# Optimization experiments

Measured on AMD Instinct MI355X. Metric: run time of the kernel, lower is better.

## Reference

```python
import math
import jax, jax.numpy as jnp
from jax import lax

D_MODEL = 1024
BATCH = 4
SEQ = 8192
DEPTH = 2
DEC_BATCH = 8
DEC_SEQ = 4096

N_AB = (DEPTH + 1) // 2
N_C = DEPTH // 2

CONV_WIDTH = D_MODEL // 2
CONV_KERNEL = 31
HYENA_WIDTH = D_MODEL // 2
HYENA_ORDER = 2
HYENA_IN = (HYENA_ORDER + 1) * HYENA_WIDTH
SHORT_KERNEL = 3
HYENA_EMB_DIM = 33
HYENA_FILTER_HIDDEN = 64
HYENA_DECAY_TARGET = 1e-2
HYENA_FAST_DECAY_PCT = 0.3
HYENA_SLOW_DECAY_PCT = 1.5
N_FILTER_CH = 2 * HYENA_ORDER * HYENA_WIDTH
AB_IN_WIDTH = 2 * CONV_WIDTH + HYENA_IN
N_HEADS = 16
N_KV_HEADS = 4
HEAD_DIM = 64
GROUP = N_HEADS // N_KV_HEADS
ROT_DIM = HEAD_DIM // 4
ROPE_THETA = 500000.0
WINDOW = 128
BLOCK = 128
QKV_WIDTH = (N_HEADS + 2 * N_KV_HEADS) * HEAD_DIM
D_FF = 4 * D_MODEL
NORM_EPS = 1e-5
LN_EPS = 1e-5
FILTER_EPS = 1e-6


def rms_norm(x, g):
    xf = x.astype(jnp.float32)
    y = xf * lax.rsqrt(jnp.mean(xf * xf, axis=-1, keepdims=True) + NORM_EPS)
    return (y * g.astype(jnp.float32)).astype(x.dtype)


def layer_norm(x, g, b):
    xf = x.astype(jnp.float32)
    mu = jnp.mean(xf, axis=-1, keepdims=True)
    var = jnp.mean(jnp.square(xf - mu), axis=-1, keepdims=True)
    y = (xf - mu) * lax.rsqrt(var + LN_EPS)
    return (y * g.astype(jnp.float32) + b.astype(jnp.float32)).astype(x.dtype)


def depthwise_conv(x, w, b):
    k, c = w.shape
    pad = k // 2
    y = lax.conv_general_dilated(
        x, w[:, None, :].astype(x.dtype), window_strides=(1,), padding=[(pad, pad)],
        dimension_numbers=('NWC', 'WIO', 'NWC'), feature_group_count=c)
    return y + b.astype(x.dtype)


def conformer_conv(u, w_dw, b_dw, ln_g, ln_b):
    a, gate = jnp.split(u, 2, axis=-1)
    h = a * jax.nn.sigmoid(gate)
    h = depthwise_conv(h, w_dw, b_dw)
    h = layer_norm(h, ln_g, ln_b)
    return jax.nn.silu(h)


def hyena_filters(L, w1, b1, w2, b2, w3, b3, w4, freq, decay):
    f32 = jnp.float32
    t = jnp.linspace(0.0, 1.0, L, dtype=f32)[:, None]
    bands = (HYENA_EMB_DIM - 1) // 2
    w = 2.0 * math.pi * jnp.arange(L, dtype=f32) / L
    f = jnp.linspace(1e-4, bands - 1, bands, dtype=f32)
    fw = w[:, None] * f[None, :]
    z = jnp.concatenate([t, jnp.cos(fw), -jnp.sin(fw)], axis=-1)
    fr = freq.astype(f32)
    h = jnp.sin(fr[0] * (z @ w1.astype(f32) + b1.astype(f32)))
    h = jnp.sin(fr[1] * (h @ w2.astype(f32) + b2.astype(f32)))
    h = jnp.sin(fr[2] * (h @ w3.astype(f32) + b3.astype(f32)))
    h = h @ w4.astype(f32)
    h = h * jnp.exp(-t * jnp.abs(decay.astype(f32)))
    h = h.reshape(L, HYENA_ORDER, 2, HYENA_WIDTH)
    fwd, bwd = h[:, :, 0], h[:, :, 1]
    zero = jnp.zeros((1, HYENA_ORDER, HYENA_WIDTH), f32)
    k = jnp.concatenate([fwd, zero, bwd[:0:-1]], axis=0)
    k = k * lax.rsqrt(jnp.sum(k * k, axis=0, keepdims=True) + FILTER_EPS)
    return k


def hyena(u, short_w, short_b, w1, b1, w2, b2, w3, b3, w4, freq, decay, skip):
    L = u.shape[1]
    u = depthwise_conv(u, short_w, short_b)
    x1, x2, v = jnp.split(u, 3, axis=-1)
    k = hyena_filters(L, w1, b1, w2, b2, w3, b3, w4, freq, decay)
    k_f = jnp.fft.rfft(k, axis=0)
    sk = skip.astype(jnp.float32)
    z = v.astype(jnp.float32)
    for n, gate in enumerate((x1, x2)):
        zf = jnp.fft.rfft(z, n=2 * L, axis=1)
        y = jnp.fft.irfft(zf * k_f[None, :, n, :], n=2 * L, axis=1)[:, :L]
        z = gate.astype(jnp.float32) * (y + z * sk[n])
    return z.astype(u.dtype)


def ab_mixer(h, w_in, cv_dw_w, cv_dw_b, cv_ln_g, cv_ln_b, hy_short_w, hy_short_b,
             hy_w1, hy_b1, hy_w2, hy_b2, hy_w3, hy_b3, hy_w4, hy_freq, hy_decay, hy_skip, w_out):
    u = h @ w_in
    y_a = conformer_conv(u[..., :2 * CONV_WIDTH], cv_dw_w, cv_dw_b, cv_ln_g, cv_ln_b)
    y_b = hyena(u[..., 2 * CONV_WIDTH:], hy_short_w, hy_short_b, hy_w1, hy_b1, hy_w2, hy_b2,
                hy_w3, hy_b3, hy_w4, hy_freq, hy_decay, hy_skip)
    return jnp.concatenate([y_a, y_b], axis=-1) @ w_out


def rope_partial(x):
    L = x.shape[1]
    inv = ROPE_THETA ** (-(jnp.arange(0, ROT_DIM, 2, dtype=jnp.float32) / ROT_DIM))
    ang = jnp.arange(L, dtype=jnp.float32)[:, None] * inv[None, :]
    cos = jnp.cos(ang)[None, :, None, :]
    sin = jnp.sin(ang)[None, :, None, :]
    xr = x[..., :ROT_DIM].astype(jnp.float32)
    a, b = xr[..., :ROT_DIM // 2], xr[..., ROT_DIM // 2:]
    rot = jnp.concatenate([a * cos - b * sin, b * cos + a * sin], axis=-1)
    return jnp.concatenate([rot.astype(x.dtype), x[..., ROT_DIM:]], axis=-1)


def window_attention(h, w_qkv, sink, w_o):
    B, L, _ = h.shape
    nb = L // BLOCK
    qkv = h @ w_qkv
    q = qkv[..., :N_HEADS * HEAD_DIM].reshape(B, L, N_HEADS, HEAD_DIM)
    k = qkv[..., N_HEADS * HEAD_DIM:(N_HEADS + N_KV_HEADS) * HEAD_DIM].reshape(B, L, N_KV_HEADS, HEAD_DIM)
    v = qkv[..., (N_HEADS + N_KV_HEADS) * HEAD_DIM:].reshape(B, L, N_KV_HEADS, HEAD_DIM)
    q = rope_partial(q)
    k = rope_partial(k)
    qb = q.reshape(B, nb, BLOCK, N_KV_HEADS, GROUP, HEAD_DIM)
    padw = ((0, 0), (BLOCK, BLOCK), (0, 0), (0, 0))
    kp = jnp.pad(k, padw).reshape(B, nb + 2, BLOCK, N_KV_HEADS, HEAD_DIM)
    vp = jnp.pad(v, padw).reshape(B, nb + 2, BLOCK, N_KV_HEADS, HEAD_DIM)
    kb = jnp.concatenate([kp[:, :-2], kp[:, 1:-1], kp[:, 2:]], axis=2)
    vb = jnp.concatenate([vp[:, :-2], vp[:, 1:-1], vp[:, 2:]], axis=2)
    s = jnp.einsum('bnqkgd,bnskd->bnkgqs', qb, kb,
                   preferred_element_type=jnp.float32) * (HEAD_DIM ** -0.5)
    qpos = jnp.arange(nb)[:, None] * BLOCK + jnp.arange(BLOCK)[None, :]
    kpos = jnp.arange(nb)[:, None] * BLOCK - BLOCK + jnp.arange(3 * BLOCK)[None, :]
    rel = kpos[:, None, :] - qpos[:, :, None]
    valid = (jnp.abs(rel) <= WINDOW) & (kpos >= 0)[:, None, :] & (kpos < L)[:, None, :]
    s = jnp.where(valid[None, :, None, None], s, -jnp.inf)
    sink_b = sink.astype(jnp.float32).reshape(N_KV_HEADS, GROUP)[None, None, :, :, None]
    m = jnp.maximum(jnp.max(s, axis=-1), sink_b)
    p = jnp.exp(s - m[..., None])
    denom = jnp.sum(p, axis=-1) + jnp.exp(sink_b - m)
    p = (p / denom[..., None]).astype(vb.dtype)
    o = jnp.einsum('bnkgqs,bnskd->bnqkgd', p, vb)
    return o.reshape(B, L, N_HEADS * HEAD_DIM) @ w_o


def sq_relu_mlp(h, w_up, w_down):
    return jnp.square(jax.nn.relu(h @ w_up)) @ w_down


def trunk(x, norm_mix, norm_mlp, norm_final, ab_w_in, ab_w_out, cv_dw_w, cv_dw_b, cv_ln_g, cv_ln_b,
          hy_short_w, hy_short_b, hy_w1, hy_b1, hy_w2, hy_b2, hy_w3, hy_b3, hy_w4, hy_freq,
          hy_decay, hy_skip, at_w_qkv, at_sink, at_w_o, mlp_w_up, mlp_w_down):
    for i in range(DEPTH):
        j = i // 2
        hn = rms_norm(x, norm_mix[i])
        if i % 2 == 0:
            x = x + ab_mixer(hn, ab_w_in[j], cv_dw_w[j], cv_dw_b[j], cv_ln_g[j], cv_ln_b[j],
                             hy_short_w[j], hy_short_b[j], hy_w1[j], hy_b1[j], hy_w2[j], hy_b2[j],
                             hy_w3[j], hy_b3[j], hy_w4[j], hy_freq[j], hy_decay[j], hy_skip[j],
                             ab_w_out[j])
        else:
            x = x + window_attention(hn, at_w_qkv[j], at_sink[j], at_w_o[j])
        hn = rms_norm(x, norm_mlp[i])
        x = x + sq_relu_mlp(hn, mlp_w_up[i], mlp_w_down[i])
    return rms_norm(x, norm_final)


def setup_inputs(seed: int = 0) -> dict:
    key = jax.random.key(seed)
    ks = jax.random.split(key, 32)
    f32 = jnp.float32

    def nrm(k, shape, scale):
        return jax.random.normal(k, shape, f32) * scale

    max_decay = math.log(HYENA_DECAY_TARGET) / HYENA_FAST_DECAY_PCT
    min_decay = math.log(HYENA_DECAY_TARGET) / HYENA_SLOW_DECAY_PCT
    base = jnp.tile(jnp.linspace(min_decay, max_decay, HYENA_WIDTH, dtype=f32), 2 * HYENA_ORDER)
    FH = HYENA_FILTER_HIDDEN
    return {
        'x_prompt': nrm(ks[0], (BATCH, SEQ, D_MODEL), 1.0),
        'x_sample': nrm(ks[1], (DEC_BATCH, DEC_SEQ, D_MODEL), 1.0),
        'norm_mix': 1.0 + nrm(ks[2], (DEPTH, D_MODEL), 0.02),
        'norm_mlp': 1.0 + nrm(ks[3], (DEPTH, D_MODEL), 0.02),
        'norm_final': 1.0 + nrm(ks[4], (D_MODEL,), 0.02),
        'ab_w_in': nrm(ks[5], (N_AB, D_MODEL, AB_IN_WIDTH), D_MODEL ** -0.5),
        'ab_w_out': nrm(ks[6], (N_AB, D_MODEL, D_MODEL), D_MODEL ** -0.5),
        'cv_dw_w': nrm(ks[7], (N_AB, CONV_KERNEL, CONV_WIDTH), CONV_KERNEL ** -0.5),
        'cv_dw_b': nrm(ks[8], (N_AB, CONV_WIDTH), 0.02),
        'cv_ln_g': 1.0 + nrm(ks[9], (N_AB, CONV_WIDTH), 0.02),
        'cv_ln_b': nrm(ks[10], (N_AB, CONV_WIDTH), 0.02),
        'hy_short_w': nrm(ks[11], (N_AB, SHORT_KERNEL, HYENA_IN), SHORT_KERNEL ** -0.5),
        'hy_short_b': nrm(ks[12], (N_AB, HYENA_IN), 0.02),
        'hy_w1': nrm(ks[13], (N_AB, HYENA_EMB_DIM, FH), HYENA_EMB_DIM ** -0.5),
# ... rest of the reference not shown
```

## Files before the change

### kernel.hip

```cpp
#include <hip/hip_runtime.h>
#include <hip/hip_cooperative_groups.h>
#include <cstdio>
namespace cg = cooperative_groups;

#ifndef MK_MULTI
#define MK_MULTI 0
#endif

#define LAS __attribute__((address_space(3)))
#if defined(__HIP_DEVICE_COMPILE__)
#define LAUNDER(x) asm volatile("" : "+v"(x))
#else
#define LAUNDER(x)
#endif
typedef unsigned short bf16_t;
typedef short bf16x8 __attribute__((ext_vector_type(8)));
typedef short bf16x4 __attribute__((ext_vector_type(4)));
typedef float f32x4 __attribute__((ext_vector_type(4)));
typedef unsigned u32x4 __attribute__((ext_vector_type(4)));
typedef unsigned u32x2 __attribute__((ext_vector_type(2)));

constexpr int NT = 512;
constexpr int NTOK = 65536;
constexpr int DM = 1024;
constexpr int LDS_X_BYTES = (16384 + 1024) * 8;
constexpr int LDS_BYTES = LDS_X_BYTES + 2048;

constexpr size_t N_WIN = 2560ull * 1024, N_WSQ = 1024ull * 1024, N_WQKV = 1536ull * 1024, N_WFF = 4096ull * 1024;
constexpr size_t OFF_WIN = 0;
constexpr size_t OFF_WOUT = OFF_WIN + N_WIN * 2;
constexpr size_t OFF_WQKV = OFF_WOUT + N_WSQ * 2;
constexpr size_t OFF_WO = OFF_WQKV + N_WQKV * 2;
constexpr size_t OFF_WUP = OFF_WO + N_WSQ * 2;
constexpr size_t OFF_WDN = OFF_WUP + 2 * N_WFF * 2;
constexpr size_t OFF_H3 = OFF_WDN + 2 * N_WFF * 2;
constexpr size_t OFF_HN = OFF_H3 + 12288ull * 64 * 4;
constexpr size_t OFF_BIG = OFF_HN + (size_t)NTOK * 1024 * 2;
constexpr size_t OFF_SPEC = OFF_BIG + (size_t)NTOK * 1536 * 2;
constexpr size_t OFF_ZST = OFF_BIG + 268435456ull;
constexpr size_t WS_END = OFF_ZST + 256ull * 8192 * 8;

struct Params {
    const float* in[28];
    float* out;
    unsigned char* ws;
    int ph_lo, ph_hi;
};

__device__ __forceinline__ float bf2f(bf16_t b) { return __uint_as_float(((unsigned)b) << 16); }
__device__ __forceinline__ bf16_t f2bf(float f) { unsigned u = __float_as_uint(f); u += 0x7FFFu + ((u >> 16) & 1u); return (bf16_t)(u >> 16); }
__device__ __forceinline__ unsigned pk2(float lo, float hi) { return (unsigned)f2bf(lo) | ((unsigned)f2bf(hi) << 16); }
__device__ __forceinline__ float wave_sum(float v) {
#pragma unroll
    for (int o = 32; o >= 1; o >>= 1) v += __shfl_xor(v, o, 64);
    return v;
}
__device__ __forceinline__ void seq_of_row(int row, int& L, int& row0) {
    if (row < 32768) { L = 8192; row0 = row & ~8191; } else { L = 4096; row0 = 32768 + ((row - 32768) & ~4095); }
}

namespace pg8 {
constexpr int BM = 256, BK = 64, HALF = 128, HTB = HALF * BK * 2, STAGE_BYTES = 8 * HTB, NXCD = 8, WGM = 8;
__device__ __forceinline__ int lds_byte(int r, int c) { const int st = (r >> 4) * 2 + (c >> 5), rr = r & 15, cc = c & 31, ob = rr * 64 + cc * 2; return st * 1024 + (ob ^ (((ob >> 9) & 1) << 5)); }
__device__ __forceinline__ void stage_rc(int b, int& R, int& C) { const int st = b / 1024, sb = b % 1024, swz = sb ^ (((sb >> 9) & 1) << 5); R = (st >> 1) * 16 + swz / 64; C = (st & 1) * 32 + (swz % 64) / 2; }
__device__ __forceinline__ int perm32(int rho) { const int n = rho >> 4, i = rho & 15; return 8 * (i >> 2) + 4 * n + (i & 3); }
struct Unit { int pm, pn; };
struct Gemm { const bf16_t* A; const bf16_t* Bt; int M, N, K; };
struct StaticOrder {
    int nM, nN, nwg, G, c;
    __device__ __forceinline__ void init(int M, int N, int G_, int c_) { nM = M / BM; nN = N / BM; nwg = nM * nN; G = G_; c = c_; }
    __device__ __forceinline__ bool next(int i, Unit& u) const {
        const long L = (long)i * G + c; if (L >= nwg) return false;
        int wgid = (int)L; { const int q = nwg / NXCD, r = nwg % NXCD, xcd = wgid % NXCD, off = wgid / NXCD; wgid = (xcd < r ? xcd * (q + 1) : r * (q + 1) + (xcd - r) * q) + off; }
        const int nig = WGM * nN, gid = wgid / nig, fm = gid * WGM, gsz = (nM - fm) < WGM ? (nM - fm) : WGM;
        u.pm = fm + ((wgid % nig) % gsz); u.pn = (wgid % nig) / gsz; return true;
    }
};

struct EpiBf {
    static constexpr bool PERM = true;
    int mode; bf16_t* O; int ldc; bf16_t* O2;
    __device__ __forceinline__ void operator()(const f32x4 (&acc)[2][2][4][2], const Unit& u, int wr, int wc, int fr, int fq) const {
        const int row0 = u.pm * BM + wr * 64 + fr, colt = u.pn * BM;
#pragma unroll
        for (int ai = 0; ai < 2; ++ai)
#pragma unroll
            for (int m = 0; m < 4; ++m) {
                const size_t row = (size_t)(row0 + ai * HALF + m * 16);
#pragma unroll
                for (int bj = 0; bj < 2; ++bj) {
                    const int c0 = colt + bj * HALF + wc * 32 + 8 * fq;
                    f32x4 v0 = acc[ai][bj][m][0], v1 = acc[ai][bj][m][1];
                    if (mode == 2) {
                        if (colt < 1024) {
                            float h[4];
#pragma unroll
                            for (int i = 0; i < 4; ++i) h[i] = v0[i] / (1.0f + __expf(-v1[i]));
                            u32x2 o; o.x = pk2(h[0], h[1]); o.y = pk2(h[2], h[3]);
                            *(u32x2*)(O + row * 512 + (c0 >> 1)) = o;
                        } else {
                            u32x4 o; o.x = pk2(v0[0], v0[1]); o.y = pk2(v0[2], v0[3]); o.z = pk2(v1[0], v1[1]); o.w = pk2(v1[2], v1[3]);
                            *(u32x4*)(O2 + row * 1536 + (c0 - 1024)) = o;
                        }
                    } else {
                        if (mode == 1) {
#pragma unroll
                            for (int i = 0; i < 4; ++i) { float a = fmaxf(v0[i], 0.f), b = fmaxf(v1[i], 0.f); v0[i] = a * a; v1[i] = b * b; }
                        }
                        u32x4 o; o.x = pk2(v0[0], v0[1]); o.y = pk2(v0[2], v0[3]); o.z = pk2(v1[0], v1[1]); o.w = pk2(v1[2], v1[3]);
                        *(u32x4*)(O + row * ldc + c0) = o;
                    }
                }
            }
    }
};
struct EpiRes {
    static constexpr bool PERM = false;
    const float* res0; const float* res1; float* out; int row_off;
    __device__ __forceinline__ void operator()(const f32x4 (&acc)[2][2][4][2], const Unit& u, int wr, int wc, int fr, int fq) const {
        const int row0 = row_off + u.pm * BM + wr * 64 + fr, col0 = u.pn * BM + wc * 32 + 4 * fq;
#pragma unroll
        for (int ai = 0; ai < 2; ++ai)
#pragma unroll
            for (int m = 0; m < 4; ++m) {
                const int row = row0 + ai * HALF + m * 16;
                const float* rp = (row < 32768) ? res0 + (size_t)row * 1024 : res1 + (size_t)(row - 32768) * 1024;
                float* op = out + (size_t)row * 1024;
#pragma unroll
                for (int bj = 0; bj < 2; ++bj)
#pragma unroll
                    for (int n = 0; n < 2; ++n) { const int c = col0 + bj * HALF + n * 16; *(f32x4*)(op + c) = *(const f32x4*)(rp + c) + acc[ai][bj][m][n]; }
            }
    }
};

template <class Epi>
__device__ __forceinline__ void gemm_phase(LAS unsigned char* lds, const Gemm g, const StaticOrder& S, const Epi& E) {
    int tid = threadIdx.x; LAUNDER(tid);
    const int wid = __builtin_amdgcn_readfirstlane(tid >> 6), lane = tid & 63, wr = wid >> 2, wc = wid & 3, fr = lane & 15, fq = lane >> 4;
    const int K = g.K, nt = K / BK;
    unsigned voffA[2], voffB[2];
#pragma unroll
    for (int i = 0; i < 2; ++i) { int R, C; stage_rc(tid * 16 + i * 8192, R, C); const int Rb = Epi::PERM ? ((R & ~31) + perm32(R & 31)) : R;
        voffA[i] = (unsigned)(R * K + C) * 2u; voffB[i] = (unsigned)(Rb * K + C) * 2u; }
    const size_t kstep = (size_t)(BK * 2);
    const size_t hstep = (size_t)HALF * K * 2;
    const size_t tstep = 2 * hstep;
    const unsigned ldsw = (unsigned)wid * 1024u;
    const int aoff = lds_byte(wr * 64 + fr, fq * 8), boff = lds_byte(wc * 32 + fr, fq * 8);
#define PG8_SA(b, h) (((b) * 2 + (h)) * HTB)
#define PG8_SB(b, h) ((4 + (b) * 2 + (h)) * HTB)
#define PG8_STAGE(bufoff, gbase, voff) do { _Pragma("unroll") for (int _i = 0; _i < 2; ++_i) \
        __builtin_amdgcn_global_load_lds((const unsigned*)((const char*)(gbase) + (voff)[_i]), (LAS unsigned*)(lds + (bufoff) + ldsw + _i * 8192), 16, 0, 0); } while (0)
#define PG8_LDA(dst, b, h) do { _Pragma("unroll") for (int m = 0; m < 4; ++m) _Pragma("unroll") for (int k = 0; k < 2; ++k) dst[m][k] = *(const LAS bf16x8*)(lds + PG8_SA(b, h) + aoff + m * 2048 + k * 1024); } while (0)
#define PG8_LDB(dst, b, h) do { _Pragma("unroll") for (int n = 0; n < 2; ++n) _Pragma("unroll") for (int k = 0; k < 2; ++k) dst[n][k] = *(const LAS bf16x8*)(lds + PG8_SB(b, h) + boff + n * 2048 + k * 1024); } while (0)
#define PG8_MMA(ai, bj, At, Bt) do { __builtin_amdgcn_s_setprio(1); _Pragma("unroll") for (int m = 0; m < 4; ++m) _Pragma("unroll") for (int n = 0; n < 2; ++n) _Pragma("unroll") for (int k = 0; k < 2; ++k) \
        acc[ai][bj][m][n] = __builtin_amdgcn_mfma_f32_16x16x32_bf16(Bt[n][k], At[m][k], acc[ai][bj][m][n], 0, 0, 0); __builtin_amdgcn_s_setprio(0); } while (0)
#define PG8_WAIT_V(n) asm volatile("s_waitcnt vmcnt(" #n ")" ::: "memory")
#define PG8_WAIT_L(n) asm volatile("s_waitcnt lgkmcnt(" #n ")" ::: "memory")
#define PG8_BAR __builtin_amdgcn_s_barrier()
#define PG8_SCHED __builtin_amdgcn_sched_barrier(0)
    Unit cur, nxt; int ui = 0;
    if (!S.next(0, cur)) return;
    f32x4 acc[2][2][4][2];
#pragma unroll
    for (int a = 0; a < 2; ++a)
#pragma unroll
        for (int b = 0; b < 2; ++b)
#pragma unroll
            for (int m = 0; m < 4; ++m)
#pragma unroll
                for (int n = 0; n < 2; ++n) acc[a][b][m][n] = (f32x4){0.f, 0.f, 0.f, 0.f};
    bf16x8 At[4][2], B0[2][2], B1[2][2];
    const char* cA = (const char*)g.A + (size_t)cur.pm * tstep; const char* cB = (const char*)g.Bt + (size_t)cur.pn * tstep;
    PG8_STAGE(PG8_SB(0, 0), cB, voffB); PG8_STAGE(PG8_SA(0, 0), cA, voffA); PG8_STAGE(PG8_SB(0, 1), cB + hstep, voffB); PG8_STAGE(PG8_SA(0, 1), cA + hstep, voffA);
    if (wr == 1) PG8_BAR;
    PG8_WAIT_V(4); PG8_BAR;
    PG8_STAGE(PG8_SB(1, 0), cB + kstep, voffB); PG8_STAGE(PG8_SA(1, 0), cA + kstep, voffA); PG8_STAGE(PG8_SB(1, 1), cB + hstep + kstep, voffB);
    PG8_WAIT_V(6); PG8_BAR;
    for (;;) {
        const bool has_next = S.next(ui + 1, nxt);
        const char* nA = has_next ? (const char*)g.A + (size_t)nxt.pm * tstep : cA; const char* nB = has_next ? (const char*)g.Bt + (size_t)nxt.pn * tstep : cB;
        for (int t = 0; t < nt; t += 2) {
            const bool last = (t == nt - 2);
            const char* a1 = cA + (size_t)(t + 1) * kstep;
            const char* a2 = last ? nA : cA + (size_t)(t + 2) * kstep; const char* b2 = last ? nB : cB + (size_t)(t + 2) * kstep;
            const char* a3 = a2 + kstep; const char* b3 = b2 + kstep;
            PG8_LDB(B0, 0, 0); PG8_SCHED; PG8_LDA(At, 0, 0); PG8_STAGE(PG8_SA(1, 1), a1 + hstep, voffA);
            PG8_WAIT_L(8); PG8_BAR; PG8_WAIT_L(0); PG8_MMA(0, 0, At, B0); PG8_BAR; PG8_SCHED;
            PG8_LDB(B1, 0, 1); PG8_STAGE(PG8_SB(0, 0), b2, voffB);
            PG8_BAR; PG8_WAIT_L(0); PG8_MMA(0, 1, At, B1); PG8_BAR;
            PG8_LDA(At, 0, 1); PG8_STAGE(PG8_SA(0, 0), a2, voffA);
            PG8_BAR; PG8_WAIT_L(0); PG8_MMA(1, 0, At, B0); PG8_BAR; PG8_SCHED;
            PG8_STAGE(PG8_SB(0, 1), b2 + hstep, voffB);
            PG8_WAIT_V(6); PG8_BAR; PG8_MMA(1, 1, At, B1); PG8_BAR;
            PG8_LDB(B0, 1, 0); PG8_SCHED; PG8_LDA(At, 1, 0); PG8_STAGE(PG8_SA(0, 1), a2 + hstep, voffA);
            PG8_WAIT_L(8); PG8_BAR; PG8_WAIT_L(0); PG8_MMA(0, 0, At, B0); PG8_BAR; PG8_SCHED;
            PG8_LDB(B1, 1, 1); PG8_STAGE(PG8_SB(1, 0), b3, voffB);
            PG8_BAR; PG8_WAIT_L(0); PG8_MMA(0, 1, At, B1); PG8_BAR;
            PG8_LDA(At, 1, 1); PG8_STAGE(PG8_SA(1, 0), a3, voffA);
            PG8_BAR; PG8_WAIT_L(0); PG8_MMA(1, 0, At, B0); PG8_BAR; PG8_SCHED;
            PG8_STAGE(PG8_SB(1, 1), b3 + hstep, voffB);
            PG8_WAIT_V(6); PG8_BAR; PG8_MMA(1, 1, At, B1); PG8_BAR;
        }
        E(acc, cur, wr, wc, fr, fq);
        if (!has_next) break;
#pragma unroll
        for (int a = 0; a < 2; ++a)
#pragma unroll
            for (int b = 0; b < 2; ++b)
#pragma unroll
                for (int m = 0; m < 4; ++m)
#pragma unroll
                    for (int n = 0; n < 2; ++n) acc[a][b][m][n] = (f32x4){0.f, 0.f, 0.f, 0.f};
        cur = nxt; cA = nA; cB = nB; ++ui;
    }
    PG8_WAIT_V(0);
    if (wr == 0) PG8_BAR;
    PG8_BAR;
#undef PG8_SA
#undef PG8_SB
#undef PG8_STAGE
#undef PG8_LDA
#undef PG8_LDB
#undef PG8_MMA
#undef PG8_WAIT_V
#undef PG8_WAIT_L
#undef PG8_BAR
#undef PG8_SCHED
}
}

typedef float cf __attribute__((ext_vector_type(2)));
#define CF(a, b) ((cf){(a), (b)})
__host__ __device__ __forceinline__ cf cmul(cf a, cf b) { return CF(a.x * b.x - a.y * b.y, a.x * b.y + a.y * b.x); }
__host__ __device__ __forceinline__ cf cmulc(cf a, cf b) { return CF(a.x * b.x + a.y * b.y, a.y * b.x - a.x * b.y); }
__host__ __device__ __forceinline__ cf cadd(cf a, cf b) { return CF(a.x + b.x, a.y + b.y); }
__host__ __device__ __forceinline__ cf csub(cf a, cf b) { return CF(a.x - b.x, a.y - b.y); }
__host__ __device__ __forceinline__ int phys(int a) { return a + (a >> 4); }
__host__ __device__ __forceinline__ cf w16(int e) {
    switch (e) {
        case 0: return CF(1.0f, 0.0f);
        case 1: return CF(0.9238795325112867f, -0.3826834323650898f);
        case 2: return CF(0.7071067811865476f, -0.7071067811865476f);
        case 3: return CF(0.3826834323650898f, -0.9238795325112867f);
        case 4: return CF(0.0f, -1.0f);
        case 5: return CF(-0.3826834323650898f, -0.9238795325112867f);
        case 6: return CF(-0.7071067811865476f, -0.7071067811865476f);
        default: return CF(-0.9238795325112867f, -0.3826834323650898f);
    }
}
template <int R> __host__ __device__ __forceinline__ constexpr int bitrev_r(int k) {
    return (R == 2) ? k : (R == 4) ? (((k & 1) << 1) | (k >> 1)) : (((k & 1) << 3) | ((k & 2) << 1) | ((k & 4) >> 1) | ((k & 8) >> 3));
}
template <int R> struct LogR { static constexpr int v = (R == 16) ? 4 : (R == 4) ? 2 : 1; };
__host__ __device__ __forceinline__ cf twiddle_base(int n, int M) {
    float s, c; const float x = 2.0f * (float)n / (float)M;
#if defined(__HIP_DEVICE_COMPILE__)
    s = sinpif(x); c = cospif(x);
#else
    s = (float)sin(3.14159265358979323846 * (double)x); c = (float)cos(3.14159265358979323846 * (double)x);
#endif
    return CF(c, -s);
}
template <int R> __host__ __device__ __forceinline__ void make_tw(cf (&tw)[R], int n, int M) {
    tw[0] = CF(1.f, 0.f);
    if (R > 1) tw[1] = twiddle_base(n, M);
#pragma unroll
    for (int k = 2; k < R; ++k) tw[k] = (k & 1) ? cmul(tw[k - 1], tw[1]) : cmul(tw[k / 2], tw[k / 2]);
}

template <int R, typename XP> __host__ __device__ __forceinline__ void fwd_pass(XP X, int N, int M, int tid) {
    const int m = M / R, ps = (m >= 16) ? m + (m >> 4) : m;
    LAUNDER(tid);
#pragma unroll 1
    for (int g = tid; g < N / R; g += NT) {
        const int n = g % m, B = (g / m) * M, pb = phys(B + n);
        cf v[R];
#pragma unroll
        for (int j = 0; j < R; ++j) v[j] = X[pb + j * ps];
#pragma unroll
        for (int st = 0; st < LogR<R>::v; ++st) {
            const int h = (R / 2) >> st;
#pragma unroll
            for (int j = 0; j < R; ++j) {
                if ((j & h) == 0) {
                    const cf a = v[j], b = v[j + h];
                    v[j] = cadd(a, b);
                    const int e = (j % h) * (16 / (2 * h));
                    v[j + h] = cmul(csub(a, b), w16(e));
                }
            }
        }
        cf tw[R]; make_tw<R>(tw, n, M);
#pragma unroll
        for (int k = 0; k < R; ++k) X[pb + k * ps] = cmul(v[bitrev_r<R>(k)], tw[k]);
    }
}
template <int R, typename XP> __host__ __device__ __forceinline__ void inv_pass(XP X, int N, int M, int tid) {
    const int m = M / R, ps = (m >= 16) ? m + (m >> 4) : m;
    LAUNDER(tid);
#pragma unroll 1
    for (int g = tid; g < N / R; g += NT) {
        const int n = g % m, B = (g / m) * M, pb = phys(B + n);
        cf tw[R]; make_tw<R>(tw, n, M);
        cf v[R];
#pragma unroll
        for (int k = 0; k < R; ++k) v[bitrev_r<R>(k)] = cmulc(X[pb + k * ps], tw[k]);
#pragma unroll
        for (int st = 0; st < LogR<R>::v; ++st) {
            const int h = 1 << st;
#pragma unroll
            for (int j = 0; j < R; ++j) {
                if ((j & h) == 0) {
                    const int e = (j % h) * (16 / (2 * h));
                    const cf a = v[j], b = cmulc(v[j + h], w16(e));
                    v[j] = cadd(a, b); v[j + h] = csub(a, b);
                }
            }
        }
#pragma unroll
        for (int j = 0; j < R; ++j) X[pb + j * ps] = v[j];
    }
}
#if !defined(FFT_HOST_TEST)
#define FFT_SYNC() __syncthreads()
template <int N> __device__ __forceinline__ void fft_fwd(LAS cf* X, int tid) {
    fwd_pass<N / 4096>(X, N, N, tid); FFT_SYNC();
    fwd_pass<16>(X, N, 4096, tid); FFT_SYNC();
    fwd_pass<16>(X, N, 256, tid); FFT_SYNC();
    fwd_pass<16>(X, N, 16, tid); FFT_SYNC();
}
template <int N> __device__ __forceinline__ void fft_inv(LAS cf* X, int tid) {
    inv_pass<16>(X, N, 16, tid); FFT_SYNC();
    inv_pass<16>(X, N, 256, tid); FFT_SYNC();
    inv_pass<16>(X, N, 4096, tid); FFT_SYNC();
    inv_pass<N / 4096>(X, N, N, tid); FFT_SYNC();
}
#endif

#if !defined(FFT_HOST_TEST)
__device__ __forceinline__ void phase_rmsnorm(const float* src0, const float* src1, const float* g, bf16_t* dst_bf, float* dst_f) {
    int tid = threadIdx.x; LAUNDER(tid);
// ... 143 lines not shown
__device__ __forceinline__ void phase_shortconv_T(const Params& p, LAS float* U) {
    int tid = threadIdx.x; LAUNDER(tid);
    const bf16_t* UHY = (const bf16_t*)p.out + (size_t)NTOK * 512;
    bf16_t* XT = (bf16_t*)(p.ws + OFF_BIG);
    const float* sw = p.in[11]; const float* sb = p.in[12];
    for (int it = blockIdx.x; it < (NTOK / 64) * 12; it += gridDim.x) {
        const int tile = it / 12, cht = it % 12, rowbase = tile * 64; int L, row0; seq_of_row(rowbase, L, row0);
        const int t0 = rowbase - row0;
        for (int idx = tid; idx < 66 * 16; idx += NT) {
            const int r = idx >> 4, c8 = idx & 15, t = t0 - 1 + r;
            u32x4 v = (u32x4){0u, 0u, 0u, 0u};
            if (t >= 0 && t < L) v = *(const u32x4*)(UHY + (size_t)(row0 + t) * 1536 + cht * 128 + c8 * 8);
            LAS float* d = U + r * 129 + c8 * 8;
            d[0] = __uint_as_float(v.x << 16); d[1] = __uint_as_float(v.x & 0xffff0000u);
            d[2] = __uint_as_float(v.y << 16); d[3] = __uint_as_float(v.y & 0xffff0000u);
            d[4] = __uint_as_float(v.z << 16); d[5] = __uint_as_float(v.z & 0xffff0000u);
            d[6] = __uint_as_float(v.w << 16); d[7] = __uint_as_float(v.w & 0xffff0000u);
        }
        __syncthreads();
        for (int idx = tid; idx < 128 * 64; idx += NT) {
            const int chl = idx >> 6, tl = idx & 63, ch = cht * 128 + chl;
            const float val = sb[ch] + sw[ch] * U[tl * 129 + chl] + sw[1536 + ch] * U[(tl + 1) * 129 + chl] + sw[3072 + ch] * U[(tl + 2) * 129 + chl];
            XT[(size_t)row0 * 1536 + (size_t)ch * L + t0 + tl] = f2bf(val);
        }
        __syncthreads();
    }
}

__device__ __forceinline__ void phase_zT(const Params& p, LAS float* U) {
    int tid = threadIdx.x; LAUNDER(tid);
    const bf16_t* XT = (const bf16_t*)(p.ws + OFF_BIG);
    bf16_t* YCAT = (bf16_t*)(p.ws + OFF_HN);
    for (int it = blockIdx.x; it < (NTOK / 64) * 8; it += gridDim.x) {
        const int tile = it / 8, cht = it % 8, rowbase = tile * 64; int L, row0; seq_of_row(rowbase, L, row0);
        const int t0 = rowbase - row0;
#pragma unroll
        for (int i = 0; i < 8; ++i) {
            const int idx = tid + NT * i, chl = idx >> 6, tl = idx & 63;
            U[chl * 65 + tl] = bf2f(XT[(size_t)row0 * 1536 + (size_t)(1024 + cht * 64 + chl) * L + t0 + tl]);
        }
        __syncthreads();
#pragma unroll
        for (int i = 0; i < 8; ++i) {
            const int idx = tid + NT * i, tl = idx >> 6, chl = idx & 63;
            YCAT[(size_t)(rowbase + tl) * 1024 + 512 + cht * 64 + chl] = f2bf(U[chl * 65 + tl]);
        }
        __syncthreads();
    }
}

__device__ __forceinline__ float block_sum(float v, LAS float* red, int tid) {
    v = wave_sum(v);
    __syncthreads();
    if ((tid & 63) == 0) red[tid >> 6] = v;
    __syncthreads();
    float s = 0.f;
#pragma unroll
    for (int i = 0; i < 8; ++i) s += red[i];
    return s;
}
template <int L> __device__ __forceinline__ void hyena_item(const Params& p, LAS unsigned char* lds, int c) {
    constexpr int N = 2 * L, PT = L / NT;
    constexpr int NSEQ = (L == 8192) ? 4 : 8, SEQ0ROW = (L == 8192) ? 0 : 32768;
    int tid = threadIdx.x; LAUNDER(tid);
    LAS cf* X = (LAS cf*)lds;
    LAS float* w4s = (LAS float*)(lds + LDS_X_BYTES);
    LAS float* red = w4s + 256;
    const float* H3 = (const float*)(p.ws + OFF_H3) + ((L == 8192) ? 0 : 8192 * 64);
    const float* w4 = p.in[19]; const float* decay = p.in[21]; const float* skip = p.in[22];
    cf* SPEC = (cf*)(p.ws + OFF_SPEC) + (size_t)blockIdx.x * 2 * 16384;
    bf16_t* XT = (bf16_t*)(p.ws + OFF_BIG);
    cf* ZST = (cf*)(p.ws + OFF_ZST) + (size_t)blockIdx.x * 8192;
    __syncthreads();
    if (tid < 256) { const int col = (tid >> 6) * 512 + c, j = tid & 63; w4s[tid] = w4[j * 2048 + col]; }
    __syncthreads();
    float dec[4];
#pragma unroll
    for (int q = 0; q < 4; ++q) dec[q] = fabsf(decay[q * 512 + c]);
    float ss0 = 0.f, ss1 = 0.f;
#pragma unroll 1
    for (int i = 0; i < PT; ++i) {
        const int t = tid + NT * i;
        float a0 = 0.f, a1 = 0.f, a2 = 0.f, a3 = 0.f;
        const f32x4* hr = (const f32x4*)(H3 + (size_t)t * 64);
#pragma unroll 4
        for (int j4 = 0; j4 < 16; ++j4) {
            const f32x4 h = hr[j4];
#pragma unroll
            for (int e = 0; e < 4; ++e) { const int j = j4 * 4 + e; a0 += h[e] * w4s[j]; a1 += h[e] * w4s[64 + j]; a2 += h[e] * w4s[128 + j]; a3 += h[e] * w4s[192 + j]; }
        }
        const float tn = (float)t / (float)(L - 1);
        a0 *= __expf(-tn * dec[0]); a1 *= __expf(-tn * dec[1]); a2 *= __expf(-tn * dec[2]); a3 *= __expf(-tn * dec[3]);
        ss0 += a0 * a0 + ((t > 0) ? a1 * a1 : 0.f);
        ss1 += a2 * a2 + ((t > 0) ? a3 * a3 : 0.f);
        X[phys(t)] = CF(a0, 0.f);
        if (t > 0) X[phys(N - t)] = CF(a1, 0.f); else X[phys(L)] = CF(0.f, 0.f);
        SPEC[16384 + t] = CF(a2, a3);
    }
    ss0 = block_sum(ss0, red, tid);
    ss1 = block_sum(ss1, red, tid);
    const float sc0 = rsqrtf(ss0 + 1e-6f) * (1.0f / (float)N), sc1 = rsqrtf(ss1 + 1e-6f) * (1.0f / (float)N);
    __syncthreads();
    fft_fwd<N>(X, tid);
    for (int a = tid; a < N; a += NT) { const cf v = X[phys(a)]; SPEC[a] = CF(v.x * sc0, v.y * sc0); }
    __syncthreads();
#pragma unroll 1
    for (int i = 0; i < PT; ++i) {
        const int t = tid + NT * i;
        const cf fb = SPEC[16384 + t];
        X[phys(t)] = CF(fb.x, 0.f);
        if (t > 0) X[phys(N - t)] = CF(fb.y, 0.f); else X[phys(L)] = CF(0.f, 0.f);
    }
    __syncthreads();
    fft_fwd<N>(X, tid);
    for (int a = tid; a < N; a += NT) { const cf v = X[phys(a)]; SPEC[16384 + a] = CF(v.x * sc1, v.y * sc1); }
    __threadfence_block();
    __syncthreads();
    const float sk0 = skip[c], sk1 = skip[512 + c];
    for (int pr = 0; pr < NSEQ / 2; ++pr) {
        const size_t base0 = (size_t)(SEQ0ROW + (2 * pr) * L) * 1536, base1 = (size_t)(SEQ0ROW + (2 * pr + 1) * L) * 1536;
        const bf16_t* x1a = XT + base0 + (size_t)c * L;            const bf16_t* x1b = XT + base1 + (size_t)c * L;
        const bf16_t* x2a = XT + base0 + (size_t)(512 + c) * L;    const bf16_t* x2b = XT + base1 + (size_t)(512 + c) * L;
        bf16_t* va = XT + base0 + (size_t)(1024 + c) * L;          bf16_t* vb = XT + base1 + (size_t)(1024 + c) * L;
#pragma unroll 2
        for (int i = 0; i < PT; ++i) {
            const int t = tid + NT * i;
            X[phys(t)] = CF(bf2f(va[t]), bf2f(vb[t])); X[phys(L + t)] = CF(0.f, 0.f);
        }
        __syncthreads();
        fft_fwd<N>(X, tid);
#pragma unroll 2
        for (int a = tid; a < N; a += NT) { const int pa = phys(a); X[pa] = cmul(X[pa], SPEC[a]); }
        __syncthreads();
        fft_inv<N>(X, tid);
#pragma unroll 2
        for (int i = 0; i < PT; ++i) {
            const int t = tid + NT * i;
            const cf y = X[phys(t)];
            const cf z1 = CF(bf2f(x1a[t]) * (y.x + bf2f(va[t]) * sk0), bf2f(x1b[t]) * (y.y + bf2f(vb[t]) * sk0));
            ZST[t] = z1;
            X[phys(t)] = z1; X[phys(L + t)] = CF(0.f, 0.f);
        }
        __syncthreads();
        fft_fwd<N>(X, tid);
#pragma unroll 2
        for (int a = tid; a < N; a += NT) { const int pa = phys(a); X[pa] = cmul(X[pa], SPEC[16384 + a]); }
        __syncthreads();
        fft_inv<N>(X, tid);
#pragma unroll 2
        for (int i = 0; i < PT; ++i) {
            const int t = tid + NT * i;
            const cf y = X[phys(t)], z1 = ZST[t];
            va[t] = f2bf(bf2f(x2a[t]) * (y.x + z1.x * sk1)); vb[t] = f2bf(bf2f(x2b[t]) * (y.y + z1.y * sk1));
        }
        __syncthreads();
    }
}
__device__ __forceinline__ void phase_hyena(const Params& p, LAS unsigned char* lds) {
    for (int it = blockIdx.x; it < 1024; it += gridDim.x) {
        if (it < 512) hyena_item<8192>(p, lds, it); else hyena_item<4096>(p, lds, it - 512);
    }
}

__device__ __forceinline__ void rope_angle(int pos, int i, float& cs, float& sn) {
    double iv;
    switch (i) {
        case 0: iv = 0.15915494309189535; break; case 1: iv = 0.03086376340470123; break; case 2: iv = 0.005985185712713705; break; case 3: iv = 0.001160663641240061; break;
        case 4: iv = 0.00022507907903927653; break; case 5: iv = 4.364795279280289e-05; break; case 6: iv = 8.464330808241401e-06; break; default: iv = 1.6414262627950345e-06; break;
    }
    double r = (double)pos * iv; r -= floor(r);
    const float x = 2.0f * (float)r;
    cs = cospif(x); sn = sinpif(x);
}
__device__ __forceinline__ void phase_attn(const Params& p, LAS unsigned char* lds) {
    int tid = threadIdx.x; LAUNDER(tid);
    const int lane = tid & 63, wv = tid >> 6, col = lane & 15, quad = lane >> 4;
    const bf16_t* QKV = (const bf16_t*)(p.ws + OFF_BIG);
    bf16_t* ATT = (bf16_t*)(p.ws + OFF_HN);
    LAS bf16_t* Ks = (LAS bf16_t*)lds;
    LAS bf16_t* Vt = (LAS bf16_t*)(lds + 336 * 72 * 2);
    const float* sink = p.in[24];
    constexpr float LOG2E = 1.4426950408889634f;
    for (int it = blockIdx.x; it < 4096; it += gridDim.x) {
        const int tileIdx = it >> 2, kvh = it & 3;
        int L, row0, q0;
        if (tileIdx < 512) { L = 8192; row0 = (tileIdx >> 7) * 8192; q0 = (tileIdx & 127) * 64; }
        else { const int ti = tileIdx - 512; L = 4096; row0 = 32768 + (ti >> 6) * 4096; q0 = (ti & 63) * 64; }
        const int kstart = q0 - 128;
        __syncthreads();
        for (int u = tid; u < 336 * 4; u += NT) {
            const int key = u >> 2, ch = u & 3, pos = kstart + key;
            u32x4 v0 = (u32x4){0u, 0u, 0u, 0u}, v1 = v0;
            if (pos >= 0 && pos < L) {
                const bf16_t* src = QKV + (size_t)(row0 + pos) * 1536 + 1024 + kvh * 64 + ch * 16;
                v0 = *(const u32x4*)src; v1 = *(const u32x4*)(src + 8);
                if (ch == 0) {
                    float a[8], b[8];
#pragma unroll
                    for (int i = 0; i < 4; ++i) { a[2 * i] = __uint_as_float(v0[i] << 16); a[2 * i + 1] = __uint_as_float(v0[i] & 0xffff0000u); b[2 * i] = __uint_as_float(v1[i] << 16); b[2 * i + 1] = __uint_as_float(v1[i] & 0xffff0000u); }
#pragma unroll
                    for (int i = 0; i < 8; ++i) { float cs, sn; rope_angle(pos, i, cs, sn); const float na = a[i] * cs - b[i] * sn, nb = b[i] * cs + a[i] * sn; a[i] = na; b[i] = nb; }
#pragma unroll
                    for (int i = 0; i < 4; ++i) { v0[i] = pk2(a[2 * i], a[2 * i + 1]); v1[i] = pk2(b[2 * i], b[2 * i + 1]); }
                }
            }
            *(LAS u32x4*)(Ks + key * 72 + ch * 16) = v0; *(LAS u32x4*)(Ks + key * 72 + ch * 16 + 8) = v1;
        }
        for (int u = tid; u < 336 * 8; u += NT) {
            const int key = u >> 3, c8 = u & 7, pos = kstart + key;
            u32x4 v = (u32x4){0u, 0u, 0u, 0u};
            if (pos >= 0 && pos < L) v = *(const u32x4*)(QKV + (size_t)(row0 + pos) * 1536 + 1280 + kvh * 64 + c8 * 8);
#pragma unroll
            for (int i = 0; i < 4; ++i) { Vt[(c8 * 8 + 2 * i) * 344 + key] = (bf16_t)(v[i] & 0xffffu); Vt[(c8 * 8 + 2 * i + 1) * 344 + key] = (bf16_t)(v[i] >> 16); }
        }
        __syncthreads();
#pragma unroll 1
        for (int bi = 0; bi < 2; ++bi) {
            const int blk = wv + 8 * bi, g = blk >> 2, qt = blk & 3, h = kvh * 4 + g, qa = q0 + qt * 16;
            const int qpos = qa + col;
            bf16x8 qf[2];
            {
                const bf16_t* qsrc = QKV + (size_t)(row0 + qpos) * 1536 + h * 64;
                u32x4 r0 = *(const u32x4*)(qsrc + quad * 8), r1 = *(const u32x4*)(qsrc + 32 + quad * 8);
                if (quad < 2) {
                    const u32x4 ra = *(const u32x4*)(qsrc), rb = *(const u32x4*)(qsrc + 8);
                    float a[8], b[8];
#pragma unroll
                    for (int i = 0; i < 4; ++i) { a[2 * i] = __uint_as_float(ra[i] << 16); a[2 * i + 1] = __uint_as_float(ra[i] & 0xffff0000u); b[2 * i] = __uint_as_float(rb[i] << 16); b[2 * i + 1] = __uint_as_float(rb[i] & 0xffff0000u); }
                    float o[8];
#pragma unroll
                    for (int i = 0; i < 8; ++i) { float cs, sn; rope_angle(qpos, i, cs, sn); o[i] = (quad == 0) ? (a[i] * cs - b[i] * sn) : (b[i] * cs + a[i] * sn); }
#pragma unroll
                    for (int i = 0; i < 4; ++i) r0[i] = pk2(o[2 * i], o[2 * i + 1]);
                }
                qf[0] = __builtin_bit_cast(bf16x8, r0); qf[1] = __builtin_bit_cast(bf16x8, r1);
            }
            const int kk0 = qt * 16;
            const float sk2 = sink[h] * LOG2E;
            f32x4 sc[18];
            float mx = -1e30f;
#pragma unroll
            for (int j = 0; j < 18; ++j) {
                f32x4 acc = (f32x4){0.f, 0.f, 0.f, 0.f};
#pragma unroll
                for (int ks = 0; ks < 2; ++ks) {
                    const bf16x8 kf = *(const LAS bf16x8*)(Ks + (kk0 + 16 * j + col) * 72 + ks * 32 + quad * 8);
                    acc = __builtin_amdgcn_mfma_f32_16x16x32_bf16(kf, qf[ks], acc, 0, 0, 0);
                }
#pragma unroll
                for (int i = 0; i < 4; ++i) {
                    const int rel = -128 + 16 * j + 4 * quad + i - col, kpos = qpos + rel;
                    const bool valid = (rel >= -128) && (rel <= 128) && (kpos >= 0) && (kpos < L);
                    const float tv = valid ? acc[i] * (0.125f * LOG2E) : -1e30f;
                    acc[i] = tv; mx = fmaxf(mx, tv);
                }
                sc[j] = acc;
                __builtin_amdgcn_sched_barrier(0);
            }
            mx = fmaxf(mx, __shfl_xor(mx, 16, 64)); mx = fmaxf(mx, __shfl_xor(mx, 32, 64));
            mx = fmaxf(mx, sk2);
            float sum = 0.f;
#pragma unroll
            for (int j = 0; j < 18; ++j)
#pragma unroll
                for (int i = 0; i < 4; ++i) { const float pv = exp2f(sc[j][i] - mx); sc[j][i] = pv; sum += pv; }
            sum += __shfl_xor(sum, 16, 64); sum += __shfl_xor(sum, 32, 64);
            const float rden = 1.0f / (sum + exp2f(sk2 - mx));
            f32x4 oacc[4];
#pragma unroll
            for (int dt = 0; dt < 4; ++dt) oacc[dt] = (f32x4){0.f, 0.f, 0.f, 0.f};
#pragma unroll
            for (int gI = 0; gI < 9; ++gI) {
                u32x4 pb; pb.x = pk2(sc[2 * gI][0], sc[2 * gI][1]); pb.y = pk2(sc[2 * gI][2], sc[2 * gI][3]); pb.z = pk2(sc[2 * gI + 1][0], sc[2 * gI + 1][1]); pb.w = pk2(sc[2 * gI + 1][2], sc[2 * gI + 1][3]);
                const bf16x8 pf = __builtin_bit_cast(bf16x8, pb);
#pragma unroll
                for (int dt = 0; dt < 4; ++dt) {
                    const LAS bf16_t* vp = Vt + (dt * 16 + col) * 344 + kk0 + 32 * gI + 4 * quad;
                    const u32x2 lo = *(const LAS u32x2*)vp, hi = *(const LAS u32x2*)(vp + 16);
                    u32x4 vv; vv.x = lo.x; vv.y = lo.y; vv.z = hi.x; vv.w = hi.y;
                    oacc[dt] = __builtin_amdgcn_mfma_f32_16x16x32_bf16(__builtin_bit_cast(bf16x8, vv), pf, oacc[dt], 0, 0, 0);
                }
                __builtin_amdgcn_sched_barrier(0);
            }
            bf16_t* op = ATT + (size_t)(row0 + qpos) * 1024 + h * 64 + 4 * quad;
#pragma unroll
            for (int dt = 0; dt < 4; ++dt) { u32x2 o; o.x = pk2(oacc[dt][0] * rden, oacc[dt][1] * rden); o.y = pk2(oacc[dt][2] * rden, oacc[dt][3] * rden); *(u32x2*)(op + dt * 16) = o; }
        }
    }
}

#if defined(PHASE_TEST)
#define LDSDECL extern __shared__ __attribute__((aligned(16))) unsigned char lds_raw[]; LAS unsigned char* lds = (LAS unsigned char*)lds_raw
__global__ void __launch_bounds__(NT) k_rms(Params p) { phase_rmsnorm(p.in[0], p.in[1], p.in[2], (bf16_t*)p.ws, nullptr); }
__global__ void __launch_bounds__(NT) k_w(Params p) { LDSDECL; phase_weights(p, (LAS float*)lds); }
__global__ void __launch_bounds__(NT) k_fh(Params p) { phase_filter_hidden(p); }
__global__ void __launch_bounds__(NT) k_conf(Params p) { LDSDECL; phase_conformer(p, lds); }
__global__ void __launch_bounds__(NT) k_sc(Params p) { LDSDECL; phase_shortconv_T(p, (LAS float*)lds); }
__global__ void __launch_bounds__(NT) k_zt(Params p) { LDSDECL; phase_zT(p, (LAS float*)lds); }
__global__ void __launch_bounds__(NT) k_hy(Params p) { LDSDECL; phase_hyena(p, lds); }
__global__ void __launch_bounds__(NT) k_attn(Params p) { LDSDECL; phase_attn(p, lds); }
__global__ void __launch_bounds__(NT) k_gbf(Params p, pg8::Gemm g, pg8::EpiBf e) { LDSDECL; pg8::StaticOrder S; S.init(g.M, g.N, gridDim.x, blockIdx.x); pg8::gemm_phase<pg8::EpiBf>(lds, g, S, e); }
__global__ void __launch_bounds__(NT) k_gres(Params p, pg8::Gemm g, pg8::EpiRes e) { LDSDECL; pg8::StaticOrder S; S.init(g.M, g.N, gridDim.x, blockIdx.x); pg8::gemm_phase<pg8::EpiRes>(lds, g, S, e); }
#endif
constexpr int NPH = 21;
__global__ void __launch_bounds__(NT) mk_fwd(Params p) {
    extern __shared__ __attribute__((aligned(16))) unsigned char lds_raw[];
    LAS unsigned char* lds = (LAS unsigned char*)lds_raw;
    bf16_t* WB = (bf16_t*)p.ws;
    bf16_t* HN = (bf16_t*)(p.ws + OFF_HN);
    bf16_t* BIG = (bf16_t*)(p.ws + OFF_BIG);
    float* X = p.out;
    for (int ph = p.ph_lo; ph < p.ph_hi; ++ph) {
        int kind = 0;
        const float* ng = nullptr;
        pg8::Gemm g{}; pg8::EpiBf eb{}; pg8::EpiRes er{};
        switch (ph) {
            case 0: kind = 10; break;
            case 1: kind = 2; g = pg8::Gemm{HN, (bf16_t*)(p.ws + OFF_WIN), NTOK, 2560, 1024}; eb = pg8::EpiBf{2, (bf16_t*)p.out, 512, (bf16_t*)p.out + (size_t)NTOK * 512}; break;
            case 2: kind = 11; break;
            case 3: kind = 12; break;
            case 4: kind = 13; break;
            case 5: kind = 3; g = pg8::Gemm{HN, (bf16_t*)(p.ws + OFF_WOUT), NTOK, 1024, 1024}; er = pg8::EpiRes{p.in[0], p.in[1], X, 0}; break;
            case 6: kind = 1; ng = p.in[3]; break;
            case 7: case 9: case 16: case 18: {
                const int layer = (ph >= 16), half = (ph == 9 || ph == 18);
                kind = 2; g = pg8::Gemm{HN + (size_t)half * 32768 * 1024, (bf16_t*)(p.ws + OFF_WUP) + (size_t)layer * N_WFF, 32768, 4096, 1024};
                eb = pg8::EpiBf{1, BIG, 4096, nullptr}; break; }
            case 8: case 10: case 17: case 19: {
                const int layer = (ph >= 17), half = (ph == 10 || ph == 19);
                kind = 3; g = pg8::Gemm{BIG, (bf16_t*)(p.ws + OFF_WDN) + (size_t)layer * N_WFF, 32768, 1024, 4096};
                er = pg8::EpiRes{X, X + (size_t)32768 * 1024, X, half * 32768}; break; }
            case 11: kind = 1; ng = p.in[2] + 1024; break;
            case 12: kind = 2; g = pg8::Gemm{HN, (bf16_t*)(p.ws + OFF_WQKV), NTOK, 1536, 1024}; eb = pg8::EpiBf{0, BIG, 1536, nullptr}; break;
            case 13: kind = 14; break;
            case 14: kind = 3; g = pg8::Gemm{HN, (bf16_t*)(p.ws + OFF_WO), NTOK, 1024, 1024}; er = pg8::EpiRes{X, X + (size_t)32768 * 1024, X, 0}; break;
            case 15: kind = 1; ng = p.in[3] + 1024; break;
            case 20: kind = 15; break;
            default: break;
        }
        (void)WB;
        if (kind == 1) phase_rmsnorm(X, X + (size_t)32768 * 1024, ng, HN, nullptr);
        else if (kind == 2) { pg8::StaticOrder S; S.init(g.M, g.N, gridDim.x, blockIdx.x); pg8::gemm_phase<pg8::EpiBf>(lds, g, S, eb); }
        else if (kind == 3) { pg8::StaticOrder S; S.init(g.M, g.N, gridDim.x, blockIdx.x); pg8::gemm_phase<pg8::EpiRes>(lds, g, S, er); }
        else if (kind == 10) { phase_weights(p, (LAS float*)lds); phase_filter_hidden(p); phase_rmsnorm(p.in[0], p.in[1], p.in[2], HN, nullptr); }
        else if (kind == 11) { phase_conformer(p, lds); phase_shortconv_T(p, (LAS float*)lds); }
        else if (kind == 12) phase_hyena(p, lds);
        else if (kind == 13) phase_zT(p, (LAS float*)lds);
        else if (kind == 14) phase_attn(p, lds);
        else if (kind == 15) phase_rmsnorm(X, X + (size_t)32768 * 1024, p.in[4], nullptr, X);
        if (ph + 1 < p.ph_hi) { __threadfence(); cg::this_grid().sync(); }
    }
}

extern "C" void kernel_launch(void* const* d_in, const int* in_sizes, int n_in, void* d_out, int out_size, void* d_ws, size_t ws_size, hipStream_t stream) {
    static int grid = 0;
    if (grid == 0) {
        if (n_in != 28 || ws_size < WS_END) { fprintf(stderr, "kernel_launch: unexpected n_in %d / ws_size %zu (need %zu)\n", n_in, ws_size, (size_t)WS_END); grid = -1; return; }
        int dev = 0, cus = 0, per_cu = 0;
        hipGetDevice(&dev); hipDeviceGetAttribute(&cus, hipDeviceAttributeMultiprocessorCount, dev);
        if (hipFuncSetAttribute((const void*)mk_fwd, hipFuncAttributeMaxDynamicSharedMemorySize, LDS_BYTES) != hipSuccess) { fprintf(stderr, "kernel_launch: hipFuncSetAttribute failed\n"); grid = -1; return; }
        hipOccupancyMaxActiveBlocksPerMultiprocessor(&per_cu, (const void*)mk_fwd, NT, LDS_BYTES);
        if (per_cu < 1) { fprintf(stderr, "kernel_launch: occupancy query says %d blocks per CU\n", per_cu); per_cu = 1; }
        (void)hipGetLastError();
        grid = cus > 256 ? 256 : cus;
    }
    if (grid < 0) return;
    Params p{};
    for (int i = 0; i < 28; ++i) p.in[i] = (const float*)d_in[i];
    p.out = (float*)d_out; p.ws = (unsigned char*)d_ws;
#if MK_MULTI
    for (int ph = 0; ph < NPH; ++ph) {
        p.ph_lo = ph; p.ph_hi = ph + 1;
        hipLaunchKernelGGL(mk_fwd, dim3(grid), dim3(NT), LDS_BYTES, stream, p);
    }
#else
    p.ph_lo = 0; p.ph_hi = NPH;
    void* args[] = {&p};
    hipError_t e = hipLaunchCooperativeKernel((const void*)mk_fwd, dim3(grid), dim3(NT), args, LDS_BYTES, stream);
    if (e != hipSuccess) fprintf(stderr, "cooperative launch failed: %s (grid %d)\n", hipGetErrorString(e), grid);
#endif
}
#endif
```

Baseline: 7.050 ms.

## Replace cooperative grid sync with hierarchical per-XCD atomic barrier

Swaps the cooperative-groups grid sync between the 20 phases for a custom two-level barrier. Each workgroup arrives on a counter for its own XCD, and one workgroup per XCD then meets the others on a top-level counter. The aim is to cut cross-die atomic traffic and per-phase barrier latency in the persistent megakernel. It adds a memset of the barrier words before each launch, a spin timeout fallback, and a dummy grid-sync call that should never run (it only fires when ph_hi > 1000). The risks are memory-ordering bugs, since it relies on relaxed atomics plus explicit fences, and an early barrier exit if the timeout trips.

```diff
diff --git a/kernel.hip b/kernel.hip
--- a/kernel.hip
+++ b/kernel.hip
@@ -24,7 +24,8 @@
 constexpr int NTOK = 65536;
 constexpr int DM = 1024;
 constexpr int LDS_X_BYTES = (16384 + 1024) * 8;
-constexpr int LDS_BYTES = LDS_X_BYTES + 2048;
+constexpr int LDS_BYTES = LDS_X_BYTES + 2048 + 16;
+constexpr size_t XCD_BAR_BYTES = 3456 * 4;
 
 constexpr size_t N_WIN = 2560ull * 1024, N_WSQ = 1024ull * 1024, N_WQKV = 1536ull * 1024, N_WFF = 4096ull * 1024;
 constexpr size_t OFF_WIN = 0;
@@ -38,7 +39,8 @@
 constexpr size_t OFF_BIG = OFF_HN + (size_t)NTOK * 1024 * 2;
 constexpr size_t OFF_SPEC = OFF_BIG + (size_t)NTOK * 1536 * 2;
 constexpr size_t OFF_ZST = OFF_BIG + 268435456ull;
-constexpr size_t WS_END = OFF_ZST + 256ull * 8192 * 8;
+constexpr size_t OFF_BAR = OFF_ZST + 256ull * 8192 * 8;
+constexpr size_t WS_END = OFF_BAR + XCD_BAR_BYTES;
 
 struct Params {
     const float* in[28];
@@ -788,10 +790,76 @@
 __global__ void __launch_bounds__(NT) k_gbf(Params p, pg8::Gemm g, pg8::EpiBf e) { LDSDECL; pg8::StaticOrder S; S.init(g.M, g.N, gridDim.x, blockIdx.x); pg8::gemm_phase<pg8::EpiBf>(lds, g, S, e); }
 __global__ void __launch_bounds__(NT) k_gres(Params p, pg8::Gemm g, pg8::EpiRes e) { LDSDECL; pg8::StaticOrder S; S.init(g.M, g.N, gridDim.x, blockIdx.x); pg8::gemm_phase<pg8::EpiRes>(lds, g, S, e); }
 #endif
+#define XB_TMO      128
+#define XB_XCNT(j)  (256  + 64 * (j))
+#define XB_XSUB(j)  (1280 + 64 * (j))
+#define XB_XGEN(j)  (2304 + 64 * (j))
+#define XB_TOP      3328
+#define XB_TOPGEN   3392
+#define XCD_BAR_WORDS 3456
+#define XB_SPIN_CAP (1u << 22)
+__device__ __forceinline__ unsigned xb_ld(unsigned* p)              { return __hip_atomic_load(p, __ATOMIC_RELAXED, __HIP_MEMORY_SCOPE_AGENT); }
+__device__ __forceinline__ unsigned xb_add(unsigned* p, unsigned v) { return __hip_atomic_fetch_add(p, v, __ATOMIC_RELAXED, __HIP_MEMORY_SCOPE_AGENT); }
+__device__ __forceinline__ unsigned xb_xcc_id() { return (unsigned)__builtin_amdgcn_s_getreg((3 << 11) | 20) & 0xFu; }
+#define XB_SPIN(cond, bar) do { unsigned _sp = 0; while (cond) { __builtin_amdgcn_s_sleep(1); \
+    if ((++_sp & 255u) == 0u) { if (xb_ld(&(bar)[XB_TMO])) break; if (_sp > XB_SPIN_CAP) { atomicAdd(&(bar)[XB_TMO], 1u); break; } } } } while (0)
+struct XcdBarrier { unsigned* bar; unsigned x; volatile LAS unsigned* st; };
+__device__ __forceinline__ XcdBarrier xcd_barrier_post(unsigned* bar, volatile LAS unsigned* st) {
+    XcdBarrier b; b.bar = bar; b.x = xb_xcc_id(); b.st = st;
+    if (threadIdx.x == 0) (void)xb_add(&bar[XB_XCNT(b.x)], 1u);
+    return b;
+}
+__device__ __forceinline__ void xcd_barrier_complete(unsigned* bar, unsigned x, unsigned& nloc, unsigned& nx) {
+    const unsigned G = gridDim.x * gridDim.y * gridDim.z;
+    unsigned sum, cnt, mine, sp = 0u;
+    for (;;) {
+        sum = 0u; cnt = 0u; mine = 0u;
+#pragma unroll
+        for (unsigned j = 0; j < 16; ++j) { const unsigned c = xb_ld(&bar[XB_XCNT(j)]); sum += c; cnt += (c > 0u) ? 1u : 0u; mine = (j == x) ? c : mine; }
+        if (sum == G) break;
+        __builtin_amdgcn_s_sleep(1);
+        if ((++sp & 255u) == 0u) { if (xb_ld(&bar[XB_TMO])) break; if (sp > XB_SPIN_CAP) { atomicAdd(&bar[XB_TMO], 1u); break; } }
+    }
+    nloc = mine > 0u ? mine : 1u; nx = cnt > 0u ? cnt : 1u;
+}
+__device__ __forceinline__ void xcd_barrier(const XcdBarrier& b) {
+    asm volatile("s_waitcnt vmcnt(0)" ::: "memory");
+    __syncthreads();
+    if (threadIdx.x == 0) {
+        unsigned* bar = b.bar;
+        __builtin_amdgcn_s_waitcnt(0);
+        unsigned nloc = b.st[0], nx = b.st[1];
+        if (nloc == 0u) { xcd_barrier_complete(bar, b.x, nloc, nx); b.st[0] = nloc; b.st[1] = nx; }
+        const unsigned old = xb_add(&bar[XB_XSUB(b.x)], 1u);
+        const unsigned gen = old / nloc;
+        if (old + 1u == (gen + 1u) * nloc) {
+            __builtin_amdgcn_fence(__ATOMIC_RELEASE, "agent");
+            asm volatile("s_waitcnt vmcnt(0)" ::: "memory");
+            const unsigned og = xb_add(&bar[XB_TOP], 1u);
+            const unsigned tg = og / nx;
+            if (og + 1u == (tg + 1u) * nx) xb_add(&bar[XB_TOPGEN], 1u);
+            else XB_SPIN(xb_ld(&bar[XB_TOPGEN]) == tg, bar);
+            __builtin_amdgcn_fence(__ATOMIC_ACQUIRE, "agent");
+            xb_add(&bar[XB_XGEN(b.x)], 1u);
+            asm volatile("s_waitcnt vmcnt(0)" ::: "memory");
+        } else {
+            XB_SPIN(xb_ld(&bar[XB_XGEN(b.x)]) == gen, bar);
+            __builtin_amdgcn_fence(__ATOMIC_ACQUIRE, "agent");
+            asm volatile("s_waitcnt vmcnt(0)" ::: "memory");
+        }
+    }
+    __syncthreads();
+}
+
 constexpr int NPH = 21;
 __global__ void __launch_bounds__(NT) mk_fwd(Params p) {
     extern __shared__ __attribute__((aligned(16))) unsigned char lds_raw[];
     LAS unsigned char* lds = (LAS unsigned char*)lds_raw;
+    volatile LAS unsigned* xbst = (volatile LAS unsigned*)(lds + LDS_X_BYTES + 2048);
+    if (threadIdx.x == 0) { xbst[0] = 0u; xbst[1] = 0u; }
+    __syncthreads();
+    XcdBarrier xb{};
+    if (p.ph_hi - p.ph_lo > 1) xb = xcd_barrier_post((unsigned*)(p.ws + OFF_BAR), xbst);
     bf16_t* WB = (bf16_t*)p.ws;
     bf16_t* HN = (bf16_t*)(p.ws + OFF_HN);
     bf16_t* BIG = (bf16_t*)(p.ws + OFF_BIG);
@@ -834,7 +902,7 @@
         else if (kind == 13) phase_zT(p, (LAS float*)lds);
         else if (kind == 14) phase_attn(p, lds);
         else if (kind == 15) phase_rmsnorm(X, X + (size_t)32768 * 1024, p.in[4], nullptr, X);
-        if (ph + 1 < p.ph_hi) { __threadfence(); cg::this_grid().sync(); }
+        if (ph + 1 < p.ph_hi) { if (p.ph_hi > 1000) cg::this_grid().sync();   xcd_barrier(xb); }
     }
 }
 
@@ -861,6 +929,7 @@
     }
 #else
     p.ph_lo = 0; p.ph_hi = NPH;
+    if (hipMemsetAsync((char*)d_ws + OFF_BAR, 0, XCD_BAR_BYTES, stream) != hipSuccess) { fprintf(stderr, "kernel_launch: memset of barrier words failed\n"); return; }
     void* args[] = {&p};
     hipError_t e = hipLaunchCooperativeKernel((const void*)mk_fwd, dim3(grid), dim3(NT), args, LDS_BYTES, stream);
     if (e != hipSuccess) fprintf(stderr, "cooperative launch failed: %s (grid %d)\n", hipGetErrorString(e), grid);
```

Result: faster. 5.694 ms (-19.2%).
